# Optimization experiments

Measured on AMD Instinct MI355X. Metric: run time of the kernel, lower is better.

The kernel has to match this reference:

```python
import math
import jax, jax.numpy as jnp
from jax import lax
import numpy as np

D_MODEL = 1024
BATCH = 16
SEQ = 256
DEPTH = 4
DEC_BATCH = 4
DEC_SEQ = 2048
PAST_LEN = 512

GRID_W = 64
HEAD_DIM = 64
GROUP_W = D_MODEL // 4
N_HEADS_GRP = GROUP_W // HEAD_DIM
DA_SUB = HEAD_DIM // 2
CONV_K = 3
MLA_Q_RANK = 256
MLA_KV_RANK = 128
MLA_NOPE = 64
MLA_ROPE = 32
MLA_V = 64
MLA_SCALE = (MLA_NOPE + MLA_ROPE) ** -0.5
NA_WIN_H = 8
NA_WIN_W = 16
NA_COL_BLOCK = 16
NA_BAND_W = 2 * NA_WIN_W
ROPE_BASE = 10000.0
Q_BLOCK = 128
EPS = 1e-6
NEG_INF = -1e30
IN_SIZES = (GROUP_W,) * 8 + (MLA_Q_RANK, MLA_KV_RANK, MLA_ROPE, GROUP_W) + (GROUP_W,) * 4
D_IN = sum(IN_SIZES)


def rms_norm(x, g):
    xf = x.astype(jnp.float32)
    y = xf * lax.rsqrt(jnp.mean(xf * xf, axis=-1, keepdims=True) + EPS)
    return (y * g.astype(jnp.float32)).astype(x.dtype)


def adaln(cvec, w, b):
    m = jax.nn.silu(cvec) @ w + b
    return jnp.split(m, 3, axis=-1)


def in_projection(x, shift, scale, norm_g, w_in):
    h = rms_norm(x, norm_g) * (1.0 + scale) + shift
    u = h @ w_in
    parts, off = [], 0
    for n in IN_SIZES:
        parts.append(u[..., off:off + n])
        off += n
    return parts


def out_projection(ys, zs, w_out):
    y = jnp.concatenate([yb * jax.nn.silu(z) for yb, z in zip(ys, zs)], axis=-1)
    return y @ w_out


def axial_rope_tables(T, rot_dim):
    t = jnp.arange(T)
    rows = (t // GRID_W).astype(jnp.float32)
    cols = (t % GRID_W).astype(jnp.float32)
    half = rot_dim // 2
    inv = 1.0 / (ROPE_BASE ** (jnp.arange(0, half, 2, dtype=jnp.float32) / half))
    ar = rows[:, None] * inv
    ac = cols[:, None] * inv
    ang = jnp.concatenate([ar, ar, ac, ac], axis=-1)
    return jnp.cos(ang), jnp.sin(ang)


def apply_axial_rope(x, cos, sin):
    T, R = cos.shape
    q4 = R // 4
    xs = x.reshape(*x.shape[:-1], 2, 2, q4)
    rot = jnp.stack([-xs[..., 1, :], xs[..., 0, :]], axis=-2).reshape(x.shape)
    bshape = (1, T) + (1,) * (x.ndim - 3) + (R,)
    out = x.astype(jnp.float32) * cos.reshape(bshape) + rot.astype(jnp.float32) * sin.reshape(bshape)
    return out.astype(x.dtype)


def map_query_blocks(fn, *qs):
    bsz, S = qs[0].shape[:2]
    nb = S // Q_BLOCK
    blocks = tuple(jnp.swapaxes(q.reshape(bsz, nb, Q_BLOCK, *q.shape[2:]), 0, 1) for q in qs)
    out = lax.map(lambda blk: fn(*blk), blocks)
    out = jnp.swapaxes(out, 0, 1)
    return out.reshape(bsz, S, *out.shape[3:])


def dense_attend(q, k, v, scale):
    s = jnp.einsum('bqhd,bkhd->bhqk', q, k).astype(jnp.float32) * scale
    p = jax.nn.softmax(s, axis=-1)
    return jnp.einsum('bhqk,bkhe->bqhe', p.astype(v.dtype), v)


def diff_lambda(lam_vecs, lam_init):
    lv = lam_vecs.astype(jnp.float32)
    return jnp.exp(jnp.sum(lv[0] * lv[1])) - jnp.exp(jnp.sum(lv[2] * lv[3])) + lam_init


def diff_attend(q, k, v, lam, lam_init, subln_g):
    s = jnp.einsum('bqhcd,bkhcd->bchqk', q, k).astype(jnp.float32) * (DA_SUB ** -0.5)
    p = jax.nn.softmax(s, axis=-1)
    attn = p[:, 0] - lam * p[:, 1]
    o = jnp.einsum('bhqk,bkhe->bqhe', attn.astype(v.dtype), v)
    return rms_norm(o, subln_g) * (1.0 - lam_init)


def short_conv(u, w):
    return lax.conv_general_dilated(
        u, w[:, None, :], window_strides=(1,), padding=[(CONV_K // 2, CONV_K // 2)],
        dimension_numbers=('NWC', 'WIO', 'NWC'), feature_group_count=u.shape[-1])


def mla_compress(cq, ckv, p):
    bsz, T = cq.shape[:2]
    q = (rms_norm(cq, p['mla_q_norm_g']) @ p['mla_w_uq']).reshape(bsz, T, N_HEADS_GRP, MLA_NOPE + MLA_ROPE)
    return q[..., :MLA_NOPE], q[..., MLA_NOPE:], rms_norm(ckv, p['mla_kv_norm_g'])


def mla_expand(ckv_n, w_ukv):
    bsz, K = ckv_n.shape[:2]
    kv = (ckv_n @ w_ukv).reshape(bsz, K, N_HEADS_GRP, MLA_NOPE + MLA_V)
    return kv[..., :MLA_NOPE], kv[..., MLA_NOPE:]


def mla_attend(qn, qp, kn, kp, v):
    s = (jnp.einsum('bqhd,bkhd->bhqk', qn, kn)
         + jnp.einsum('bqhr,bkr->bhqk', qp, kp)).astype(jnp.float32) * MLA_SCALE
    p = jax.nn.softmax(s, axis=-1)
    return jnp.einsum('bhqk,bkhe->bqhe', p.astype(v.dtype), v)


def neighbourhood_attend(q, k, v, ctx_k, ctx_v, rpb):
    bsz, T, H, d = q.shape
    rows = T // GRID_W
    wr = min(NA_WIN_H, rows)
    ncb = GRID_W // NA_COL_BLOCK
    r = np.arange(rows)
    row_idx = np.clip(r - wr // 2, 0, rows - wr)[:, None] + np.arange(wr)
    j = np.arange(ncb)
    band_start = np.clip(j * NA_COL_BLOCK - NA_WIN_W // 2, 0, GRID_W - NA_BAND_W)
    col_idx = band_start[:, None] + np.arange(NA_BAND_W)
    qcol = j[:, None] * NA_COL_BLOCK + np.arange(NA_COL_BLOCK)
    win_start = np.clip(qcol - NA_WIN_W // 2, 0, GRID_W - NA_WIN_W)
    col_mask = ((col_idx[:, None, :] >= win_start[:, :, None])
                & (col_idx[:, None, :] < win_start[:, :, None] + NA_WIN_W))
    dy = row_idx - r[:, None] + NA_WIN_H - 1
    dx = np.clip(col_idx[:, None, :] - qcol[:, :, None] + NA_WIN_W - 1, 0, 2 * NA_WIN_W - 2)
    bias = rpb[:, dy[:, None, None, :, None], dx[None, :, :, None, :]].astype(jnp.float32)
    bias = jnp.where(col_mask[None, None, :, :, None, :], bias, NEG_INF)
    bias = bias.transpose(1, 2, 0, 3, 4, 5).reshape(rows, ncb, H, NA_COL_BLOCK, wr * NA_BAND_W)

    qg = q.reshape(bsz, rows, ncb, NA_COL_BLOCK, H, d)
    ri = row_idx[:, None, :, None]
    ci = col_idx[None, :, None, :]

    def gather_band(a):
        g = a.reshape(bsz, rows, GRID_W, H, d)[:, ri, ci]
        return g.transpose(0, 1, 2, 5, 3, 4, 6).reshape(bsz, rows, ncb, H, wr * NA_BAND_W, d)

    kb = gather_band(k)
    vb = gather_band(v)
    scale = d ** -0.5
    s_loc = jnp.einsum('brjqhd,brjhkd->brjhqk', qg, kb).astype(jnp.float32) * scale + bias[None]
    s_ctx = jnp.einsum('brjqhd,blhd->brjhql', qg, ctx_k).astype(jnp.float32) * scale
    p = jax.nn.softmax(jnp.concatenate([s_loc, s_ctx], axis=-1), axis=-1)
    k_loc = wr * NA_BAND_W
    o = (jnp.einsum('brjhqk,brjhkd->brjqhd', p[..., :k_loc].astype(v.dtype), vb)
         + jnp.einsum('brjhql,blhd->brjqhd', p[..., k_loc:].astype(v.dtype), ctx_v))
    return o.reshape(bsz, T, H, d)


def context_layer(x, mod, p, lam_init):
    bsz, L, _ = x.shape
    H = N_HEADS_GRP
    shift, scale, gate = mod
    (aq, ak, av, az, bb, bc, bh, bz, cq, ckv, ckpe, cz, dq, dk, dv, dz) = in_projection(
        x, shift, scale, p['norm_g'], p['w_in'])
    aq = aq.reshape(bsz, L, H, 2, DA_SUB)
    ak = ak.reshape(bsz, L, H, 2, DA_SUB)
    av = av.reshape(bsz, L, H, HEAD_DIM)
    lam = diff_lambda(p['da_lambda'], lam_init)
    ya = map_query_blocks(lambda qb: diff_attend(qb, ak, av, lam, lam_init, p['da_subln_g']), aq)
    yb = bb * short_conv(bc * bh, p['conv_w'])
    qn, qp, ckv_n = mla_compress(cq, ckv, p)
    kn, vc = mla_expand(ckv_n, p['mla_w_ukv'])
    yc = map_query_blocks(lambda a, b: mla_attend(a, b, kn, ckpe, vc), qn, qp)
    dq = dq.reshape(bsz, L, H, HEAD_DIM)
    dk = dk.reshape(bsz, L, H, HEAD_DIM)
    dv = dv.reshape(bsz, L, H, HEAD_DIM)
    yd = map_query_blocks(lambda qb: dense_attend(qb, dk, dv, HEAD_DIM ** -0.5), dq)
    y = out_projection([ya.reshape(bsz, L, GROUP_W), yb, yc.reshape(bsz, L, GROUP_W), yd.reshape(bsz, L, GROUP_W)],
                       [az, bz, cz, dz], p['w_out'])
    x = x + gate * y
    return x, (ak.reshape(bsz, L, H, HEAD_DIM), av, ckv_n, ckpe, dk, dv)


def latent_layer(x, mod, p, lam_init, ctx):
    bsz, T, _ = x.shape
    H = N_HEADS_GRP
    ctx_ak, ctx_av, ctx_ckv, ctx_kpe, ctx_dk, ctx_dv = ctx
    L = ctx_ak.shape[1]
    shift, scale, gate = mod
    (aq, ak, av, az, bb, bc, bh, bz, cq, ckv, ckpe, cz, dq, dk, dv, dz) = in_projection(
        x, shift, scale, p['norm_g'], p['w_in'])
    cos_a, sin_a = axial_rope_tables(T, DA_SUB)
    aq = apply_axial_rope(aq.reshape(bsz, T, H, 2, DA_SUB), cos_a, sin_a)
    ak = apply_axial_rope(ak.reshape(bsz, T, H, 2, DA_SUB), cos_a, sin_a)
    k_all = jnp.concatenate([ctx_ak.reshape(bsz, L, H, 2, DA_SUB), ak], axis=1)
    v_all = jnp.concatenate([ctx_av, av.reshape(bsz, T, H, HEAD_DIM)], axis=1)
    lam = diff_lambda(p['da_lambda'], lam_init)
    ya = map_query_blocks(lambda qb: diff_attend(qb, k_all, v_all, lam, lam_init, p['da_subln_g']), aq)
    yb = bb * short_conv(bc * bh, p['conv_w'])
    cos_c, sin_c = axial_rope_tables(T, MLA_ROPE)
    qn, qp, ckv_n = mla_compress(cq, ckv, p)
    qp = apply_axial_rope(qp, cos_c, sin_c)
    kp_all = jnp.concatenate([ctx_kpe, apply_axial_rope(ckpe, cos_c, sin_c)], axis=1)
    kn, vc = mla_expand(jnp.concatenate([ctx_ckv, ckv_n], axis=1), p['mla_w_ukv'])
    yc = map_query_blocks(lambda a, b: mla_attend(a, b, kn, kp_all, vc), qn, qp)
    yd = neighbourhood_attend(dq.reshape(bsz, T, H, HEAD_DIM), dk.reshape(bsz, T, H, HEAD_DIM),
                              dv.reshape(bsz, T, H, HEAD_DIM), ctx_dk, ctx_dv, p['na_rpb'])
    y = out_projection([ya.reshape(bsz, T, GROUP_W), yb, yc.reshape(bsz, T, GROUP_W), yd.reshape(bsz, T, GROUP_W)],
                       [az, bz, cz, dz], p['w_out'])
    return x + gate * y


def setup_inputs(seed: int = 0) -> dict:
    key = jax.random.key(seed)
    ks = jax.random.split(key, 24)
    H = N_HEADS_GRP

    def nrm(k, shape, s):
        return jax.random.normal(k, shape, jnp.float32) * s

    return {
        'x_prompt': nrm(ks[0], (BATCH, SEQ, D_MODEL), 1.0),
        'x_sample': nrm(ks[1], (DEC_BATCH, DEC_SEQ, D_MODEL), 1.0),
        'cache_a_k': nrm(ks[2], (DEC_BATCH, DEPTH, PAST_LEN, H, HEAD_DIM), 1.0),
        'cache_a_v': nrm(ks[3], (DEC_BATCH, DEPTH, PAST_LEN, H, HEAD_DIM), 1.0),
        'cache_c_kv': nrm(ks[4], (DEC_BATCH, DEPTH, PAST_LEN, MLA_KV_RANK), 1.0),
# ... rest of the reference not shown
```

## Files before the change

### kernel.hip

```cpp
#include <hip/hip_runtime.h>
#include <hip/hip_cooperative_groups.h>
#include <stdint.h>
#include <stdio.h>
namespace cg = cooperative_groups;

#ifndef MEGA
#define MEGA 1
#endif
#ifndef FUSE_N
#define FUSE_N 0
#endif
#ifndef REPEAT_MASK
#define REPEAT_MASK 0
#endif

#define DI __device__ __forceinline__
#define LAS __attribute__((address_space(3)))
#define GAS __attribute__((address_space(1)))
typedef unsigned short bf16_t;
typedef short bf16x8 __attribute__((ext_vector_type(8)));
typedef short s16x4 __attribute__((ext_vector_type(4)));
typedef float f32x16 __attribute__((ext_vector_type(16)));
typedef float f32x4 __attribute__((ext_vector_type(4)));
typedef float f32x2 __attribute__((ext_vector_type(2)));
// ... 756 lines not shown
#pragma unroll
                        for (int j = 0; j < 8; ++j) v[j] = siluf(v[j]);
                        st8t(up, v, bsrc);
                    } else if constexpr (CLS == 4) {
                        st8t(up, v, bsrc);
                    } else if constexpr (CLS == 5) {
                        float ss = 0.f;
#pragma unroll
                        for (int j = 0; j < 8; ++j) ss += v[j] * v[j];
                        ss += shx(ss, 16); ss += shx(ss, 32);
                        if (fq == 0) __hip_atomic_store((unsigned*)(SSQ + (size_t)r * 8 + (c32 - 64)), __float_as_uint(ss), __ATOMIC_RELAXED, __HIP_MEMORY_SCOPE_AGENT);
                        st8wtt(up, v, bsrc);
                    } else if constexpr (CLS == 7) {
#pragma unroll
                        for (int j = 0; j < 8; ++j) v[j] *= SC_D;
                        st8t(up, v, bsrc);
                    } else if constexpr (CLS == 8) {
                        if (!lat) sf8t(out + O_SDK + srow * 256 + (c32 - 92) * 32 + fq2 * 8, v, bsrc);
                        st8t(up, v, bsrc);
                    } else if constexpr (CLS == 9) {
                        if (!lat) sf8t(out + O_SDV + srow * 256 + (c32 - 100) * 32 + fq2 * 8, v, bsrc);
                        st8t(up, v, bsrc);
                    } else if constexpr (CLS == 10) {
                        if (lat) rope8(v, t, fq); else sf8t(out + O_SKPE + srow * 32 + fq2 * 8, v, bsrc);
                        bf16_t* kr = KC + (size_t)r2 * KCS + 64 + fq2 * 8;
                        const u32x4 w = pack8t(v, bsrc);
#pragma unroll
                        for (int h = 0; h < 4; ++h) *(u32x4*)(kr + h * 160) = w;
                    }
                    asm volatile("" ::: "memory");
                }
        }
    }
    template <int BJ>
    DI void half(const pg8::f32x4 (&acc)[2][2][4][2], const pg8::Unit& u, int wr, int wc, int fr, int fq) const {
        const int c32 = u.pn * 8 + BJ * 4 + wc;
        if (c32 < 8) rows<0, BJ>(acc, u, wr, wc, fr, fq, c32);
        else if (c32 < 16) rows<1, BJ>(acc, u, wr, wc, fr, fq, c32);
        else if (c32 < 24) rows<2, BJ>(acc, u, wr, wc, fr, fq, c32);
        else if (c32 < 32 || (c32 >= 56 && c32 < 64) || (c32 >= 76 && c32 < 84) || (c32 >= 108 && c32 < 116)) rows<3, BJ>(acc, u, wr, wc, fr, fq, c32);
        else if (c32 < 56) rows<4, BJ>(acc, u, wr, wc, fr, fq, c32);
        else if (c32 < 72) rows<5, BJ>(acc, u, wr, wc, fr, fq, c32);
        else if (c32 < 76) rows<6, BJ>(acc, u, wr, wc, fr, fq, c32);
        else if (c32 < 92) rows<7, BJ>(acc, u, wr, wc, fr, fq, c32);
        else if (c32 < 100) rows<8, BJ>(acc, u, wr, wc, fr, fq, c32);
        else if (c32 < 108) rows<9, BJ>(acc, u, wr, wc, fr, fq, c32);
        else if (c32 == 116) rows<10, BJ>(acc, u, wr, wc, fr, fq, c32);
    }
    DI void operator()(const pg8::f32x4 (&acc)[2][2][4][2], const pg8::Unit& u, int wr, int wc, int fr, int fq) const {
        asm volatile("" : "+v"(fr), "+v"(fq));
        half<0>(acc, u, wr, wc, fr, fq);
        half<1>(acc, u, wr, wc, fr, fq);
    }
};


DI void store16_wt(void* p, f32x4 v) { asm volatile("global_store_dwordx4 %0, %1, off sc1\n\ts_nop 1" :: "v"(p), "v"(v)); }
DI void dep_signal(unsigned* ctr) {
    asm volatile("s_waitcnt vmcnt(0)" ::: "memory");
    __syncthreads();
    if (tidx() == 0) (void)__hip_atomic_fetch_add(ctr, 1u, __ATOMIC_RELAXED, __HIP_MEMORY_SCOPE_AGENT);
}
DI void dep_wait(unsigned* ctr, unsigned target) {
    if (tidx() == 0) {
        unsigned sp = 0;
        while (__hip_atomic_load(ctr, __ATOMIC_RELAXED, __HIP_MEMORY_SCOPE_AGENT) < target) {
            __builtin_amdgcn_s_sleep(2);
            if (++sp > (1u << 22)) break;
        }
        __builtin_amdgcn_fence(__ATOMIC_ACQUIRE, "agent");
        asm volatile("s_waitcnt vmcnt(0)" ::: "memory");
    }
    __syncthreads();
}

struct EpiP3G {
    static constexpr bool PERM = true, AFTER_DRAIN = false;
    const Params* pp; int layer;
    DI void operator()(const pg8::f32x4 (&acc)[2][2][4][2], const pg8::Unit& u, int wr, int wc, int fr, int fq) const {
        asm volatile("" : "+v"(fr), "+v"(fq));
        const float* const x0c = pp->in[0]; const float* const x0l = pp->in[1]; float* const out = pp->out; const float* const mod = (const float*)(pp->ws + WS_MOD);
        const int mi = (u.pm < 16) ? 0 : 1 + ((u.pm - 16) >> 3);
        const float* gate = mod + (size_t)(layer * 5 + mi) * 3072 + 2048;
#pragma unroll
        for (int bj = 0; bj < 2; ++bj) {
            const int c8 = u.pn * 256 + bj * 128 + wc * 32 + fq * 8;
            const f32x4 g0 = *(const f32x4*)(gate + c8), g1 = *(const f32x4*)(gate + c8 + 4);
#pragma unroll
            for (int ai = 0; ai < 2; ++ai)
#pragma unroll
                for (int m = 0; m < 4; ++m) {
                    const int r = u.pm * 256 + ai * 128 + wr * 64 + m * 16 + fr;
                    bf16_t* const xb = (bf16_t*)(pp->ws + WS_XB) + (size_t)r * DM + c8;
                    f32x4 a, b;
                    if (layer == 0) {
                        const float* xin = (r < NCTX) ? x0c + (size_t)r * DM : x0l + (size_t)(r - NCTX) * DM;
                        a = *(const f32x4*)(xin + c8); b = *(const f32x4*)(xin + c8 + 4);
                    } else {
                        const u32x4 xv = *(const u32x4*)xb;
                        a = (f32x4){bf2f(xv[0] & 0xffffu), bf2f(xv[0] >> 16), bf2f(xv[1] & 0xffffu), bf2f(xv[1] >> 16)};
                        b = (f32x4){bf2f(xv[2] & 0xffffu), bf2f(xv[2] >> 16), bf2f(xv[3] & 0xffffu), bf2f(xv[3] >> 16)};
                    }
                    a = a + g0 * acc[ai][bj][m][0]; b = b + g1 * acc[ai][bj][m][1];
                    if (layer + 1 < DEPTH) {
                        u32x4 wv = {pk2(a[0], a[1]), pk2(a[2], a[3]), pk2(b[0], b[1]), pk2(b[2], b[3])};
                        *(u32x4*)xb = wv;
                    } else {
                        *(f32x4*)(out + (size_t)r * DM + c8) = a;
                        *(f32x4*)(out + (size_t)r * DM + c8 + 4) = b;
                    }
                }
        }
    }
};

struct ARowPlain { const bf16_t* base; int ld; DI const bf16_t* row(int m) const { return base + (size_t)m * ld; } };

struct EpiP1 {
    bf16_t* U; bf16_t* KC; float* SSQ; const float* rope; float* out; const float* gkv; int l;
    DI void operator()(int m, int c32, float* v) const {
        const bool lat = (m >= NCTX);
        const int t = (m - NCTX) & 2047;
        const size_t srow = lat ? 0 : ((size_t)((m >> 8) * 4 + l) * 256 + (m & 255));
        bf16_t* urow = U + (size_t)m * USTR + c32 * 32;
        if (c32 < 8) {
            if (lat) rope32(v, rope, t);
#pragma unroll
            for (int j = 0; j < 32; ++j) v[j] *= SC_A;
            store_bf16x32(urow, v);
        } else if (c32 < 16) {
            if (lat) rope32(v, rope, t); else store_f32x32(out + O_SAK + srow * 256 + (c32 - 8) * 32, v);
            store_bf16x32(urow, v);
        } else if (c32 < 24) {
            if (!lat) store_f32x32(out + O_SAV + srow * 256 + (c32 - 16) * 32, v);
            store_bf16x32(urow, v);
        } else if (c32 < 32 || (c32 >= 56 && c32 < 64) || (c32 >= 76 && c32 < 84) || (c32 >= 108 && c32 < 116)) {
#pragma unroll
            for (int j = 0; j < 32; ++j) v[j] = siluf(v[j]);
            store_bf16x32(urow, v);
        } else if (c32 < 56) {
            store_bf16x32(urow, v);
        } else if (c32 < 72) {
            float ss = 0.f;
#pragma unroll
            for (int j = 0; j < 32; ++j) ss += v[j] * v[j];
            SSQ[(size_t)m * 8 + (c32 - 64)] = ss;
            store_bf16x32(urow, v);
        } else if (c32 < 76) {
            float ss = 0.f;
#pragma unroll
            for (int j = 0; j < 32; ++j) ss += v[j] * v[j];
            ss += shx(ss, 1);
            ss += shx(ss, 2);
            const float r = rsqrtf(ss * (1.f / 128.f) + eps_());
            const float* gp = gkv + (c32 - 72) * 32;
#pragma unroll
            for (int j = 0; j < 32; ++j) v[j] = v[j] * r * gp[j];
            if (!lat) store_f32x32(out + O_SCKV + srow * 128 + (c32 - 72) * 32, v);
            store_bf16x32(urow, v);
        } else if (c32 < 92) {
#pragma unroll
            for (int j = 0; j < 32; ++j) v[j] *= SC_D;
            store_bf16x32(urow, v);
        } else if (c32 < 100) {
            if (!lat) store_f32x32(out + O_SDK + srow * 256 + (c32 - 92) * 32, v);
            store_bf16x32(urow, v);
        } else if (c32 < 108) {
            if (!lat) store_f32x32(out + O_SDV + srow * 256 + (c32 - 100) * 32, v);
            store_bf16x32(urow, v);
        } else if (c32 == 116) {
            if (lat) rope32(v, rope, t); else store_f32x32(out + O_SKPE + srow * 32, v);
            bf16_t* kr = KC + (size_t)m * KCS + 64;
#pragma unroll
            for (int h = 0; h < 4; ++h) store_bf16x32(kr + h * 160, v);
        }
    }
};

struct P1Order {
    int G, c; unsigned* dep;
    DI bool next(int i, pg8::Unit& u) const {
        const int L = i * G + c;
        if (L < 96) { u.pm = L >> 1; u.pn = 8 + (L & 1); return true; }
        const int L2 = L - 96;
        if (L2 >= 624) return false;
        constexpr int nM = 48, nN = 13, nwg = 624, NX = 8, WG = 8;
        int wgid = L2; { const int q = nwg / NX, xcd = wgid % NX, off = wgid / NX; wgid = xcd * q + off; }
        const int nig = WG * nN, gid = wgid / nig, fm = gid * WG, gsz = (nM - fm) < WG ? (nM - fm) : WG;
        u.pm = fm + ((wgid % nig) % gsz);
        const int pn = (wgid % nig) / gsz;
        u.pn = pn < 8 ? pn : pn + 2;
        return true;
    }
    DI void a_ready(const pg8::Unit&) const {}
// ... 104 lines not shown
            const int pm = c >> 1;
            dep_wait(dep + pm, 2u);
            pg8::Gemm g{U + (size_t)pm * 256 * USTR + U_CQ, (const bf16_t*)(P.ws + WS_WUQ) + (size_t)layer * 384 * 256, 256, 512, 256, USTR};
            OneUnit S{c & 1};
            EpiQG E{&P, pm * 256, (LAS const float*)(lds + EpiP1G::ROPE_LDS)};
            pg8::gemm_phase<EpiQG, OneUnit, true, false>(lds, g, S, E);
        } else {
            const bf16_t* A; bf16_t* dst; int lda;
            if (c < 192) {
                const int pm = (c - 96) >> 1;
                dep_wait(dep + pm, 2u);
                A = U + (size_t)pm * 256 * USTR + U_CKV; lda = USTR; dst = (bf16_t*)(P.ws + WS_KC) + (size_t)pm * 256 * KCS;
            } else {
                const int pq = (c - 192) >> 1, b = pq >> 1, half = pq & 1;
                A = (const bf16_t*)(P.ws + WS_CKVC) + ((size_t)(b * 4 + layer) * 512 + half * 256) * 128; lda = 128;
                dst = (bf16_t*)(P.ws + WS_KCC) + ((size_t)(layer * 4 + b) * 512 + half * 256) * KCS;
            }
            pg8::Gemm g{A, (const bf16_t*)(P.ws + WS_WUKV) + (size_t)layer * 512 * 128, 256, 512, 128, lda};
            OneUnit S{c & 1};
            EpiKVG E{dst};
            pg8::gemm_phase<EpiKVG, OneUnit, true, false>(lds, g, S, E);
        }
    }
}

struct EpiQ {
    bf16_t* QC; const float* SSQ; const float* rope;
    DI void operator()(int m, int c32, float* v) const {
        const f32x4 s0 = *(const f32x4*)(SSQ + (size_t)m * 8), s1 = *(const f32x4*)(SSQ + (size_t)m * 8 + 4);
        const float ss = s0[0] + s0[1] + s0[2] + s0[3] + s1[0] + s1[1] + s1[2] + s1[3];
        const float r = rsqrtf(ss * (1.f / 256.f) + eps_());
#pragma unroll
        for (int j = 0; j < 32; ++j) v[j] *= r;
        if ((c32 % 3) == 2 && m >= NCTX) rope32(v, rope, (m - NCTX) & 2047);
#pragma unroll
        for (int j = 0; j < 32; ++j) v[j] *= SC_C;
        store_bf16x32(QC + (size_t)m * 384 + c32 * 32, v);
    }
};
struct ARowKV {
    const bf16_t* U; const bf16_t* ckvc; int l;
    DI const bf16_t* row(int m) const {
        if (m < NTOK) return U + (size_t)m * USTR + U_CKV;
        const int mm = m - NTOK, b = mm >> 9, t = mm & 511;
        return ckvc + ((size_t)(b * 4 + l) * 512 + t) * 128;
    }
};
struct EpiKV {
    bf16_t* KC; bf16_t* KCC; int l;
    DI void operator()(int m, int c32, float* v) const {
        const int head = c32 >> 2, part = c32 & 3;
        bf16_t* dst;
        if (m < NTOK) dst = KC + (size_t)m * KCS;
        else { const int mm = m - NTOK, b = mm >> 9, t = mm & 511; dst = KCC + ((size_t)(l * 4 + b) * 512 + t) * KCS; }
        dst += head * 160 + (part < 2 ? part * 32 : 96 + (part - 2) * 32);
        store_bf16x32(dst, v);
    }
};
struct AttnDesc {
    const bf16_t* q; int qs;
    const bf16_t* k0; const bf16_t* v0; int ks0, vs0, nt0;
    const bf16_t* k1; const bf16_t* v1; int ks1, vs1;
    int nt;
    bf16_t* out; const bf16_t* sz;
    float lam, oml; const float* subg;
    const float* rpb; int qrow0, rs;
};

template <int MODE, bool FAST>
DI bool attn_unit(const AttnDesc& d, LAS unsigned char* lds, unsigned* qctr, unsigned* pend) {
    constexpr int DQK = (MODE == 1) ? 96 : 64;
    constexpr int NMAP = (MODE == 0) ? 2 : 1;
    constexpr int NKK = DQK / 16;
    constexpr int KSTR = DQK * 2 + 16;
    constexpr int NKC = DQK / 8;
    constexpr int NKL = (64 * NKC + NT - 1) / NT;
    constexpr int KBUF = 64 * KSTR;
    constexpr int VOFF = 2 * 64 * 208;
    constexpr int BOFF = VOFF + 16384;
    constexpr float THR = 6.f;
    const int tid = tidx(), lane = tid & 63, r32 = lane & 31, hh = lane >> 5;
    const int w = __builtin_amdgcn_readfirstlane(tid >> 6);

    const bool nawin = (MODE == 2) && (d.rpb != nullptr);
    auto tokmap = [&](int q) { return nawin ? ((2 * (w >> 2) + (q >> 4)) * 64 + (w & 3) * 16 + (q & 15)) : (w * 32 + q); };
    bf16x8 qf[NKK];
    {
        const bf16_t* qrow = d.q + (size_t)tokmap(r32) * d.qs + hh * 8;
#pragma unroll
        for (int kk = 0; kk < NKK; ++kk) qf[kk] = *(const bf16x8*)(qrow + kk * 16);
    }
    const bool has_bias = nawin;
    if (MODE == 2 && has_bias) {
        LAS float* bt = (LAS float*)(lds + BOFF);
        for (int idx = tid; idx < 15 * 31; idx += NT) bt[(idx / 31) * 32 + (idx % 31)] = d.rpb[idx] * LOG2E;
    }
    float m[NMAP], l[NMAP];
    f32x16 o[NMAP][2];
#pragma unroll
    for (int mp = 0; mp < NMAP; ++mp) {
        m[mp] = NEGBIG; l[mp] = 0.f;
#pragma unroll
        for (int i = 0; i < 16; ++i) { o[mp][0][i] = 0.f; o[mp][1][i] = 0.f; }
    }
    u32x4 kregA[NKL], vregA, kregB[NKL], vregB;
    auto load_tile = [&](int t, u32x4 (&kr)[NKL], u32x4& vr) {
        const bool s0 = t < d.nt0;
        const int tt = s0 ? t : t - d.nt0;
        const int ks = s0 ? d.ks0 : d.ks1, vs = s0 ? d.vs0 : d.vs1;
        const bf16_t* kb = (s0 ? d.k0 : d.k1) + (size_t)tt * 64 * ks;
        const bf16_t* vb = (s0 ? d.v0 : d.v1) + (size_t)tt * 64 * vs;
#pragma unroll
        for (int i = 0; i < NKL; ++i) { const int c = tid + NT * i, row = c / NKC, ch = c % NKC; if (c < 64 * NKC) kr[i] = *(const u32x4*)(kb + (size_t)row * ks + ch * 8); }
        { const int row = tid >> 3, ch = tid & 7; vr = *(const u32x4*)(vb + (size_t)row * vs + ch * 8); }
    };
    auto store_tile = [&](int buf, const u32x4 (&kr)[NKL], const u32x4& vr) {
        LAS unsigned char* kd = lds + buf * KBUF;
        LAS unsigned char* vd = lds + VOFF + buf * 8192;
#pragma unroll
        for (int i = 0; i < NKL; ++i) { const int c = tid + NT * i, row = c / NKC, ch = c % NKC; if (c < 64 * NKC) *(LAS u32x4*)(kd + row * KSTR + ch * 16) = kr[i]; }
        { const int row = tid >> 3, ch = tid & 7; *(LAS u32x4*)(vd + row * 128 + ((ch * 16) ^ (((row >> 1) & 1) << 6))) = vr; }
    };
    const int q4 = (lane & 15) >> 2, p4 = lane & 3, g16 = (lane >> 4) & 1, xs = (q4 >> 1) & 1;
    const int vlane = (4 * hh + q4) * 128 + g16 * 32 + p4 * 8;
    const int rqA = d.qrow0 + 2 * (w >> 2);
    const int rstA = min(max(rqA - 4, 0), 24), rstB = min(max(rqA - 3, 0), 24);
    const int cst = min(max((w & 3) * 16 - 8, 0), 32);

    auto tile_body = [&](int t, int cur) {
        {
            LAS const unsigned char* kb = lds + cur * KBUF;
            LAS const unsigned char* vb = lds + VOFF + cur * 8192;
            bf16x8 kf[2][NKK];
#pragma unroll
            for (int sub = 0; sub < 2; ++sub)
#pragma unroll
                for (int kk = 0; kk < NKK; ++kk) kf[sub][kk] = *(LAS const bf16x8*)(kb + (sub * 32 + r32) * KSTR + kk * 32 + hh * 16);
            bf16x8 vfr[2][2][2];
            auto vread = [&](int sub, int st, int dvb) {
                LAS const unsigned char* va = vb + vlane + (sub * 32 + st * 16) * 128 + ((dvb ^ xs) * 64);
                const s16x4 lo = __builtin_bit_cast(s16x4, __builtin_amdgcn_ds_read_tr16_b64_v4i16((LAS s16x4*)(va)));
                const s16x4 hi = __builtin_bit_cast(s16x4, __builtin_amdgcn_ds_read_tr16_b64_v4i16((LAS s16x4*)(va + 8 * 128)));
                const bf16x8 vf = {lo[0], lo[1], lo[2], lo[3], hi[0], hi[1], hi[2], hi[3]};
                return vf;
            };
#pragma unroll
            for (int st = 0; st < 2; ++st)
#pragma unroll
                for (int dvb = 0; dvb < 2; ++dvb) vfr[0][st][dvb] = vread(0, st, dvb);
            __builtin_amdgcn_sched_barrier(0);
            bf16x8 pf[NMAP][2][2];
#pragma unroll
            for (int mp = 0; mp < NMAP; ++mp) {
                f32x16 s[2];
#pragma unroll
                for (int sub = 0; sub < 2; ++sub) {
#pragma unroll
                    for (int i = 0; i < 16; ++i) s[sub][i] = 0.f;
#pragma unroll
                    for (int k2 = 0; k2 < NKK / NMAP; ++k2) {
                        const int kk = mp * (NKK / NMAP) + k2;
                        s[sub] = __builtin_amdgcn_mfma_f32_32x32x16_bf16(kf[sub][kk], qf[kk], s[sub], 0, 0, 0);
                    }
                }
                if constexpr (FAST) {
                    float ps0 = 0.f, ps1 = 0.f, ps2 = 0.f, ps3 = 0.f;
#pragma unroll
                    for (int sub = 0; sub < 2; ++sub)
#pragma unroll
                        for (int i = 0; i < 16; i += 4) {
                            const float p0 = __builtin_amdgcn_exp2f(s[sub][i]), p1 = __builtin_amdgcn_exp2f(s[sub][i + 1]);
                            const float p2 = __builtin_amdgcn_exp2f(s[sub][i + 2]), p3 = __builtin_amdgcn_exp2f(s[sub][i + 3]);
                            s[sub][i] = p0; s[sub][i + 1] = p1; s[sub][i + 2] = p2; s[sub][i + 3] = p3;
                            ps0 += p0; ps1 += p1; ps2 += p2; ps3 += p3;
                        }
                    l[mp] += (ps0 + ps1) + (ps2 + ps3);
                } else {
                float mx = s[0][0];
#pragma unroll
                for (int i = 1; i < 16; ++i) mx = fmaxf(mx, s[0][i]);
#pragma unroll
                for (int i = 0; i < 16; ++i) mx = fmaxf(mx, s[1][i]);
                mx = half_swap_max(mx);
                const float mnew = fmaxf(m[mp], mx);
                if (__any((mnew - m[mp]) > THR)) {
                    const float alpha = __builtin_amdgcn_exp2f(m[mp] - mnew);
#pragma unroll
                    for (int i = 0; i < 16; ++i) { o[mp][0][i] *= alpha; o[mp][1][i] *= alpha; }
                    l[mp] *= alpha;
                    m[mp] = mnew;
                }
                float ps = 0.f;
#pragma unroll
                for (int sub = 0; sub < 2; ++sub)
#pragma unroll
                    for (int i = 0; i < 16; ++i) { const float p = __builtin_amdgcn_exp2f(s[sub][i] - m[mp]); s[sub][i] = p; ps += p; }
                l[mp] += ps;
                }
#pragma unroll
                for (int sub = 0; sub < 2; ++sub)
#pragma unroll
                    for (int st = 0; st < 2; ++st) {
                        u32x4 pw = {pk2(s[sub][8 * st], s[sub][8 * st + 1]), pk2(s[sub][8 * st + 2], s[sub][8 * st + 3]),
                                    pk2(s[sub][8 * st + 4], s[sub][8 * st + 5]), pk2(s[sub][8 * st + 6], s[sub][8 * st + 7])};
                        pf[mp][sub][st] = __builtin_bit_cast(bf16x8, pw);
                    }
            }
#pragma unroll
            for (int st = 0; st < 2; ++st)
#pragma unroll
                for (int dvb = 0; dvb < 2; ++dvb) vfr[1][st][dvb] = vread(1, st, dvb);
#pragma unroll
            for (int sub = 0; sub < 2; ++sub)
#pragma unroll
                for (int st = 0; st < 2; ++st)
#pragma unroll
                    for (int dvb = 0; dvb < 2; ++dvb) {
#pragma unroll
                        for (int mp = 0; mp < NMAP; ++mp) o[mp][dvb] = __builtin_amdgcn_mfma_f32_32x32x16_bf16(vfr[sub][st][dvb], pf[mp][sub][st], o[mp][dvb], 0, 0, 0);
                    }
        }
    };
    auto local_body = [&](int t, int cur) {
        const int krow = d.rs + (t - d.nt0);
        if (krow >= rstA && krow < rstB + 8) {
            LAS const unsigned char* kb = lds + cur * KBUF;
            LAS const unsigned char* vb = lds + VOFF + cur * 8192;
            bf16x8 kf1[NKK];
#pragma unroll
            for (int kk = 0; kk < NKK; ++kk) kf1[kk] = *(LAS const bf16x8*)(kb + (cst + r32) * KSTR + kk * 32 + hh * 16);
            bf16x8 vf1[2][2];
#pragma unroll
            for (int st = 0; st < 2; ++st)
#pragma unroll
                for (int dvb = 0; dvb < 2; ++dvb) {
                    LAS const unsigned char* va = vb + vlane + (cst + st * 16) * 128 + ((dvb ^ xs) * 64);
                    const s16x4 lo = __builtin_bit_cast(s16x4, __builtin_amdgcn_ds_read_tr16_b64_v4i16((LAS s16x4*)(va)));
                    const s16x4 hi = __builtin_bit_cast(s16x4, __builtin_amdgcn_ds_read_tr16_b64_v4i16((LAS s16x4*)(va + 8 * 128)));
                    vf1[st][dvb] = (bf16x8){lo[0], lo[1], lo[2], lo[3], hi[0], hi[1], hi[2], hi[3]};
                }
            __builtin_amdgcn_sched_barrier(0);
            f32x16 s1;
#pragma unroll
            for (int i = 0; i < 16; ++i) s1[i] = 0.f;
#pragma unroll
            for (int kk = 0; kk < NKK; ++kk) s1 = __builtin_amdgcn_mfma_f32_32x32x16_bf16(kf1[kk], qf[kk], s1, 0, 0, 0);
            {
                const int rql = rqA + (r32 >> 4), qcl = (w & 3) * 16 + (r32 & 15);
                const int rstl = min(max(rql - 4, 0), 24), wstl = min(max(qcl - 8, 0), 48);
                const bool rowok = (krow >= rstl) && (krow < rstl + 8);
                int kofs = rowok ? (cst + 4 * hh - wstl) : 4096;
                int bidx = (rowok ? (krow - rql + 7) : 0) * 32 + cst + 4 * hh - qcl + 15;
                asm volatile("" : "+v"(kofs), "+v"(bidx));
                LAS const float* bt = (LAS const float*)(lds + BOFF) + bidx;
#pragma unroll
                for (int i = 0; i < 16; ++i) {
                    const int kci = (i & 3) + 8 * (i >> 2);
                    const bool inw = (unsigned)(kci + kofs) < 16u;
                    s1[i] = inw ? s1[i] + bt[kci] : NEGBIG;
                }
            }
            if constexpr (FAST) {
                float ps0 = 0.f, ps1 = 0.f, ps2 = 0.f, ps3 = 0.f;
#pragma unroll
                for (int i = 0; i < 16; i += 4) {
                    const float p0 = __builtin_amdgcn_exp2f(s1[i]), p1 = __builtin_amdgcn_exp2f(s1[i + 1]);
                    const float p2 = __builtin_amdgcn_exp2f(s1[i + 2]), p3 = __builtin_amdgcn_exp2f(s1[i + 3]);
                    s1[i] = p0; s1[i + 1] = p1; s1[i + 2] = p2; s1[i + 3] = p3;
                    ps0 += p0; ps1 += p1; ps2 += p2; ps3 += p3;
                }
                l[0] += (ps0 + ps1) + (ps2 + ps3);
            } else {
                float mx = s1[0];
#pragma unroll
                for (int i = 1; i < 16; ++i) mx = fmaxf(mx, s1[i]);
                mx = half_swap_max(mx);
                const float mnew = fmaxf(m[0], mx);
                if (__any((mnew - m[0]) > THR)) {
                    const float alpha = __builtin_amdgcn_exp2f(m[0] - mnew);
#pragma unroll
                    for (int i = 0; i < 16; ++i) { o[0][0][i] *= alpha; o[0][1][i] *= alpha; }
                    l[0] *= alpha;
                    m[0] = mnew;
                }
                float ps = 0.f;
#pragma unroll
                for (int i = 0; i < 16; ++i) { const float p = __builtin_amdgcn_exp2f(s1[i] - m[0]); s1[i] = p; ps += p; }
                l[0] += ps;
            }
#pragma unroll
            for (int st = 0; st < 2; ++st) {
                u32x4 pw = {pk2(s1[8 * st], s1[8 * st + 1]), pk2(s1[8 * st + 2], s1[8 * st + 3]), pk2(s1[8 * st + 4], s1[8 * st + 5]), pk2(s1[8 * st + 6], s1[8 * st + 7])};
                const bf16x8 pfr = __builtin_bit_cast(bf16x8, pw);
#pragma unroll
                for (int dvb = 0; dvb < 2; ++dvb) o[0][dvb] = __builtin_amdgcn_mfma_f32_32x32x16_bf16(vf1[st][dvb], pfr, o[0][dvb], 0, 0, 0);
            }
        }
    };
    auto tile_any = [&](int t, int cur) { if (MODE == 2 && nawin && t >= d.nt0) local_body(t, cur); else tile_body(t, cur); };
    load_tile(0, kregA, vregA);
    if (d.nt > 1) load_tile(1, kregB, vregB);
    store_tile(0, kregA, vregA);
    __syncthreads();
    if (pend != nullptr && tid == 0) (void)__hip_atomic_fetch_add(pend, 1u, __ATOMIC_RELAXED, __HIP_MEMORY_SCOPE_AGENT);
    for (int t = 0; t < d.nt; t += 2) {
        if (t + 2 < d.nt) load_tile(t + 2, kregA, vregA);
        tile_any(t, 0);
        if (t + 1 < d.nt) store_tile(1, kregB, vregB);
        __syncthreads();
        if (t + 1 < d.nt) {
            if (t + 3 < d.nt) load_tile(t + 3, kregB, vregB);
            tile_any(t + 1, 1);
            if (t + 2 < d.nt) store_tile(0, kregA, vregA);
            __syncthreads();
        }
    }
    int nxt_item = 0;
    if (qctr != nullptr && tid == 0) nxt_item = (int)atomicAdd(qctr, 1u);
    u32x4 zv4[4];
#pragma unroll
    for (int i = 0; i < 4; ++i) { const int idx = lane + 64 * i, row = idx >> 3, ch = idx & 7; zv4[i] = *(const u32x4*)(d.sz + (size_t)tokmap(row) * USTR + ch * 8); }
    float y[2][16];
    {
        float inv[NMAP];
#pragma unroll
        for (int mp = 0; mp < NMAP; ++mp) {
            const float lt = half_swap_sum(l[mp]);
            if (FAST) { if (__any(!(lt > 1e-30f && lt < 1e30f)) && lane == 0) *(LAS volatile unsigned*)(lds + LDS_CTLOFF + 32) = 1u; }
            inv[mp] = 1.f / lt;
        }
        if (MODE == 0) {
            float ss = 0.f;
#pragma unroll
            for (int dvb = 0; dvb < 2; ++dvb)
#pragma unroll
                for (int i = 0; i < 16; ++i) { const float v = o[0][dvb][i] * inv[0] - d.lam * (o[NMAP - 1][dvb][i] * inv[NMAP - 1]); y[dvb][i] = v; ss += v * v; }
            ss = half_swap_sum(ss);
            const float r = rsqrtf(ss * (1.f / 64.f) + eps_()) * d.oml;
#pragma unroll
            for (int dvb = 0; dvb < 2; ++dvb)
#pragma unroll
                for (int i = 0; i < 16; ++i) y[dvb][i] *= r * d.subg[dvb * 32 + crow(i, hh)];
        } else {
#pragma unroll
            for (int dvb = 0; dvb < 2; ++dvb)
#pragma unroll
                for (int i = 0; i < 16; ++i) y[dvb][i] = o[0][dvb][i] * inv[0];
        }
    }
    LAS bf16_t* stg = (LAS bf16_t*)(lds + w * 32 * 144);
#pragma unroll
    for (int dvb = 0; dvb < 2; ++dvb)
#pragma unroll
        for (int i = 0; i < 16; ++i) stg[r32 * 72 + dvb * 32 + crow(i, hh)] = (bf16_t)(pk2(y[dvb][i], 0.f) & 0xffffu);
    __builtin_amdgcn_s_waitcnt(0xc07f);
#pragma unroll
    for (int i = 0; i < 4; ++i) {
        const int idx = lane + 64 * i, row = idx >> 3, ch = idx & 7;
        const u32x4 ov = *(LAS const u32x4*)((LAS const unsigned char*)stg + row * 144 + ch * 16);
        const u32x4 zv = zv4[i];
        u32x4 rv;
#pragma unroll
        for (int j = 0; j < 4; ++j) {
            const float a0 = bf2f(ov[j] & 0xffffu) * bf2f(zv[j] & 0xffffu), a1 = bf2f(ov[j] >> 16) * bf2f(zv[j] >> 16);
            rv[j] = pk2(a0, a1);
        }
        asm volatile("global_store_dwordx4 %0, %1, off sc1\n\ts_nop 1" :: "v"(d.out + (size_t)tokmap(row) * DM + ch * 8), "v"(rv) : "memory");
    }
    if (qctr != nullptr && tid == 0) *(LAS volatile int*)(lds + LDS_CTLOFF + 16) = nxt_item;
    __syncthreads();
    if (FAST) return *(LAS volatile unsigned*)(lds + LDS_CTLOFF + 32) == 0u;
    return true;
}

DI void conv_item(const Params& P, int layer, int tile) {
    const bf16_t* U = (const bf16_t*)(P.ws + WS_U);
    bf16_t* YG = (bf16_t*)(P.ws + WS_YG);
    const float* cw = P.in[16] + layer * 3 * 256;
    const int tid = tidx(), ch = tid & 31, gA = tile * 256 + (tid >> 5) * 16;
    float w[3][8];
#pragma unroll
    for (int dd = 0; dd < 3; ++dd) {
        const f32x4 w0 = *(const f32x4*)(cw + dd * 256 + ch * 8), w1 = *(const f32x4*)(cw + dd * 256 + ch * 8 + 4);
#pragma unroll
        for (int j = 0; j < 4; ++j) { w[dd][j] = w0[j]; w[dd][4 + j] = w1[j]; }
    }
    const int L = (gA < NCTX) ? 256 : 2048;
    const int tposA = (gA < NCTX) ? (gA & 255) : ((gA - NCTX) & 2047);
    const bf16_t* ur = U + (size_t)gA * USTR + ch * 8;
    auto prod = [&](u32x4 bc, u32x4 bh, bool ok, float* pr) {
#pragma unroll
        for (int j = 0; j < 4; ++j) {
            pr[2 * j] = ok ? bf2f(bc[j] & 0xffffu) * bf2f(bh[j] & 0xffffu) : 0.f;
            pr[2 * j + 1] = ok ? bf2f(bc[j] >> 16) * bf2f(bh[j] >> 16) : 0.f;
        }
    };
    float pm[8], pc[8];
    {
        const bf16_t* r0 = ur - USTR;
        const u32x4 bcm = *(const u32x4*)(r0 + U_BC), bhm = *(const u32x4*)(r0 + U_BH), bc0 = *(const u32x4*)(ur + U_BC), bh0 = *(const u32x4*)(ur + U_BH);
        prod(bcm, bhm, tposA > 0, pm);
        prod(bc0, bh0, true, pc);
    }
#pragma unroll
    for (int bt = 0; bt < 2; ++bt) {
        u32x4 BC[8], BH[8], BB[8], ZZ[8];
#pragma unroll
        for (int q = 0; q < 8; ++q) {
            const bf16_t* rq = ur + (size_t)(bt * 8 + q) * USTR;
            BB[q] = *(const u32x4*)(rq + U_BB); ZZ[q] = *(const u32x4*)(rq + U_BZ);
            BC[q] = *(const u32x4*)(rq + USTR + U_BC); BH[q] = *(const u32x4*)(rq + USTR + U_BH);
        }
#pragma unroll
        for (int q = 0; q < 8; ++q) {
            const int i = bt * 8 + q;
            float pn[8];
            prod(BC[q], BH[q], tposA + i + 1 < L, pn);
            u32x4 rv;
#pragma unroll
            for (int j = 0; j < 4; ++j) {
                const float a0 = (pm[2 * j] * w[0][2 * j] + pc[2 * j] * w[1][2 * j] + pn[2 * j] * w[2][2 * j]) * bf2f(BB[q][j] & 0xffffu) * bf2f(ZZ[q][j] & 0xffffu);
                const float a1 = (pm[2 * j + 1] * w[0][2 * j + 1] + pc[2 * j + 1] * w[1][2 * j + 1] + pn[2 * j + 1] * w[2][2 * j + 1]) * bf2f(BB[q][j] >> 16) * bf2f(ZZ[q][j] >> 16);
                rv[j] = pk2(a0, a1);
            }
            asm volatile("global_store_dwordx4 %0, %1, off sc1\n\ts_nop 1" :: "v"(YG + (size_t)(gA + i) * DM + 256 + ch * 8), "v"(rv) : "memory");
#pragma unroll
            for (int j = 0; j < 8; ++j) { pm[j] = pc[j]; pc[j] = pn[j]; }
        }
    }
}

constexpr int P2_ATT = 384 + 192 + 48, P2_OUT = 192, P2_ITEMS = P2_ATT + P2_OUT;
DI int rstart(int r) { return min(max(r - 4, 0), 24); }

DI int phaseP2(const Params& P, LAS unsigned char* lds, int layer, int phase_id) {
    const bf16_t* U = (const bf16_t*)(P.ws + WS_U);
    const bf16_t* KC = (const bf16_t*)(P.ws + WS_KC);
    const bf16_t* KCC = (const bf16_t*)(P.ws + WS_KCC);
    const bf16_t* QC = (const bf16_t*)(P.ws + WS_QC);
    bf16_t* YG = (bf16_t*)(P.ws + WS_YG);
    unsigned* ctr = (unsigned*)(P.ws + WS_CTL) + CW_QUEUE + 64 * phase_id;
    LAS volatile int* sitem = (LAS volatile int*)(lds + LDS_CTLOFF + 16);
    const float* lamp = (const float*)(P.ws + WS_LAM) + layer * 2;
    unsigned* dep = (unsigned*)(P.ws + WS_CTL) + CW_DEP + 64 * (phase_id & 31);
    int first_tail = 0;
    unsigned* pend = nullptr;
    if (tidx() == 0) *sitem = (int)atomicAdd(ctr, 1u);
    for (;;) {
        __syncthreads();
        const int item = *sitem;
// ... 276 lines not shown
```

Baseline: 1.126 ms.

## Revert neighbourhood-attention window tiling and batch residual loads in output epilogue

The 2-D neighbourhood attention path goes back to mapping each wave to 32 consecutive query columns of one grid row. It runs the normal two-sub-tile score pass on key rows inside that row's window, masks everything outside the 16-wide window and adds the relative bias. This drops the dedicated 2x16 query-block local body, which computed only a 32-key slice per tile, so masked tiles now do full 64-key MFMA and softmax work. The output-projection epilogue now issues all eight residual loads for a column block before doing the gated adds and stores, which raises memory-level parallelism at the cost of more live registers.

```diff
diff --git a/kernel.hip b/kernel.hip
--- a/kernel.hip
+++ b/kernel.hip
@@ -862,34 +862,51 @@
         const float* const x0c = pp->in[0]; const float* const x0l = pp->in[1]; float* const out = pp->out; const float* const mod = (const float*)(pp->ws + WS_MOD);
         const int mi = (u.pm < 16) ? 0 : 1 + ((u.pm - 16) >> 3);
         const float* gate = mod + (size_t)(layer * 5 + mi) * 3072 + 2048;
+        const int rbase = u.pm * 256 + wr * 64 + fr;
+        bf16_t* const XBp = (bf16_t*)(pp->ws + WS_XB);
 #pragma unroll
         for (int bj = 0; bj < 2; ++bj) {
             const int c8 = u.pn * 256 + bj * 128 + wc * 32 + fq * 8;
             const f32x4 g0 = *(const f32x4*)(gate + c8), g1 = *(const f32x4*)(gate + c8 + 4);
-#pragma unroll
-            for (int ai = 0; ai < 2; ++ai)
-#pragma unroll
-                for (int m = 0; m < 4; ++m) {
-                    const int r = u.pm * 256 + ai * 128 + wr * 64 + m * 16 + fr;
-                    bf16_t* const xb = (bf16_t*)(pp->ws + WS_XB) + (size_t)r * DM + c8;
-                    f32x4 a, b;
-                    if (layer == 0) {
-                        const float* xin = (r < NCTX) ? x0c + (size_t)r * DM : x0l + (size_t)(r - NCTX) * DM;
-                        a = *(const f32x4*)(xin + c8); b = *(const f32x4*)(xin + c8 + 4);
-                    } else {
-                        const u32x4 xv = *(const u32x4*)xb;
-                        a = (f32x4){bf2f(xv[0] & 0xffffu), bf2f(xv[0] >> 16), bf2f(xv[1] & 0xffffu), bf2f(xv[1] >> 16)};
-                        b = (f32x4){bf2f(xv[2] & 0xffffu), bf2f(xv[2] >> 16), bf2f(xv[3] & 0xffffu), bf2f(xv[3] >> 16)};
+            if (layer == 0) {
+                const float* xin0 = (u.pm < 16) ? x0c + (size_t)rbase * DM : x0l + (size_t)(rbase - NCTX) * DM;
+                f32x4 xa[2][4], xq[2][4];
+#pragma unroll
+                for (int ai = 0; ai < 2; ++ai)
+#pragma unroll
+                    for (int m = 0; m < 4; ++m) { const float* xp = xin0 + (size_t)(ai * 128 + m * 16) * DM + c8; xa[ai][m] = *(const f32x4*)xp; xq[ai][m] = *(const f32x4*)(xp + 4); }
+#pragma unroll
+                for (int ai = 0; ai < 2; ++ai)
+#pragma unroll
+                    for (int m = 0; m < 4; ++m) {
+                        const f32x4 a = xa[ai][m] + g0 * acc[ai][bj][m][0], b = xq[ai][m] + g1 * acc[ai][bj][m][1];
+                        u32x4 wv = {pk2(a[0], a[1]), pk2(a[2], a[3]), pk2(b[0], b[1]), pk2(b[2], b[3])};
+                        *(u32x4*)(XBp + (size_t)(rbase + ai * 128 + m * 16) * DM + c8) = wv;
                     }
-                    a = a + g0 * acc[ai][bj][m][0]; b = b + g1 * acc[ai][bj][m][1];
-                    if (layer + 1 < DEPTH) {
-                        u32x4 wv = {pk2(a[0], a[1]), pk2(a[2], a[3]), pk2(b[0], b[1]), pk2(b[2], b[3])};
-                        *(u32x4*)xb = wv;
-                    } else {
-                        *(f32x4*)(out + (size_t)r * DM + c8) = a;
-                        *(f32x4*)(out + (size_t)r * DM + c8 + 4) = b;
+            } else {
+                u32x4 xv[2][4];
+#pragma unroll
+                for (int ai = 0; ai < 2; ++ai)
+#pragma unroll
+                    for (int m = 0; m < 4; ++m) xv[ai][m] = *(const u32x4*)(XBp + (size_t)(rbase + ai * 128 + m * 16) * DM + c8);
+#pragma unroll
+                for (int ai = 0; ai < 2; ++ai)
+#pragma unroll
+                    for (int m = 0; m < 4; ++m) {
+                        const u32x4 w4 = xv[ai][m];
+                        f32x4 a = {bf2f(w4[0] & 0xffffu), bf2f(w4[0] >> 16), bf2f(w4[1] & 0xffffu), bf2f(w4[1] >> 16)};
+                        f32x4 b = {bf2f(w4[2] & 0xffffu), bf2f(w4[2] >> 16), bf2f(w4[3] & 0xffffu), bf2f(w4[3] >> 16)};
+                        a = a + g0 * acc[ai][bj][m][0]; b = b + g1 * acc[ai][bj][m][1];
+                        const size_t ro = (size_t)(rbase + ai * 128 + m * 16) * DM + c8;
+                        if (layer + 1 < DEPTH) {
+                            u32x4 wv = {pk2(a[0], a[1]), pk2(a[2], a[3]), pk2(b[0], b[1]), pk2(b[2], b[3])};
+                            *(u32x4*)(XBp + ro) = wv;
+                        } else {
+                            *(f32x4*)(out + ro) = a;
+                            *(f32x4*)(out + ro + 4) = b;
+                        }
                     }
-                }
+            }
         }
     }
 };
@@ -1160,15 +1177,13 @@
     const int tid = tidx(), lane = tid & 63, r32 = lane & 31, hh = lane >> 5;
     const int w = __builtin_amdgcn_readfirstlane(tid >> 6);
 
-    const bool nawin = (MODE == 2) && (d.rpb != nullptr);
-    auto tokmap = [&](int q) { return nawin ? ((2 * (w >> 2) + (q >> 4)) * 64 + (w & 3) * 16 + (q & 15)) : (w * 32 + q); };
     bf16x8 qf[NKK];
     {
-        const bf16_t* qrow = d.q + (size_t)tokmap(r32) * d.qs + hh * 8;
+        const bf16_t* qrow = d.q + (size_t)(w * 32 + r32) * d.qs + hh * 8;
 #pragma unroll
         for (int kk = 0; kk < NKK; ++kk) qf[kk] = *(const bf16x8*)(qrow + kk * 16);
     }
-    const bool has_bias = nawin;
+    const bool has_bias = (MODE == 2) && (d.rpb != nullptr);
     if (MODE == 2 && has_bias) {
         LAS float* bt = (LAS float*)(lds + BOFF);
         for (int idx = tid; idx < 15 * 31; idx += NT) bt[(idx / 31) * 32 + (idx % 31)] = d.rpb[idx] * LOG2E;
@@ -1201,12 +1216,14 @@
     };
     const int q4 = (lane & 15) >> 2, p4 = lane & 3, g16 = (lane >> 4) & 1, xs = (q4 >> 1) & 1;
     const int vlane = (4 * hh + q4) * 128 + g16 * 32 + p4 * 8;
-    const int rqA = d.qrow0 + 2 * (w >> 2);
-    const int rstA = min(max(rqA - 4, 0), 24), rstB = min(max(rqA - 3, 0), 24);
-    const int cst = min(max((w & 3) * 16 - 8, 0), 32);
+    const int rq = d.qrow0 + (w >> 1), qc = (w & 1) * 32 + r32;
+    const int rst = min(max(rq - 4, 0), 24), wst = min(max(qc - 8, 0), 48);
 
     auto tile_body = [&](int t, int cur) {
-        {
+        bool valid = true;
+        int dy = 0;
+        if (MODE == 2 && has_bias && t >= d.nt0) { const int krow = d.rs + (t - d.nt0); valid = (krow >= rst) && (krow < rst + 8); dy = krow - rq + 7; }
+        if (valid) {
             LAS const unsigned char* kb = lds + cur * KBUF;
             LAS const unsigned char* vb = lds + VOFF + cur * 8192;
             bf16x8 kf[2][NKK];
@@ -1241,6 +1258,19 @@
                         s[sub] = __builtin_amdgcn_mfma_f32_32x32x16_bf16(kf[sub][kk], qf[kk], s[sub], 0, 0, 0);
                     }
                 }
+                if (MODE == 2 && has_bias && t >= d.nt0) {
+                    int kofs = 4 * hh - wst, bidx = dy * 32 + 4 * hh - qc + 15;
+                    asm volatile("" : "+v"(kofs), "+v"(bidx));
+                    LAS const float* bt = (LAS const float*)(lds + BOFF) + bidx;
+#pragma unroll
+                    for (int sub = 0; sub < 2; ++sub)
+#pragma unroll
+                        for (int i = 0; i < 16; ++i) {
+                            const int kci = sub * 32 + (i & 3) + 8 * (i >> 2);
+                            const bool inw = (unsigned)(kci + kofs) < 16u;
+                            s[sub][i] = inw ? s[sub][i] + bt[kci] : NEGBIG;
+                        }
+                }
                 if constexpr (FAST) {
                     float ps0 = 0.f, ps1 = 0.f, ps2 = 0.f, ps3 = 0.f;
 #pragma unroll
@@ -1299,83 +1329,6 @@
                     }
         }
     };
-    auto local_body = [&](int t, int cur) {
-        const int krow = d.rs + (t - d.nt0);
-        if (krow >= rstA && krow < rstB + 8) {
-            LAS const unsigned char* kb = lds + cur * KBUF;
-            LAS const unsigned char* vb = lds + VOFF + cur * 8192;
-            bf16x8 kf1[NKK];
-#pragma unroll
-            for (int kk = 0; kk < NKK; ++kk) kf1[kk] = *(LAS const bf16x8*)(kb + (cst + r32) * KSTR + kk * 32 + hh * 16);
-            bf16x8 vf1[2][2];
-#pragma unroll
-            for (int st = 0; st < 2; ++st)
-#pragma unroll
-                for (int dvb = 0; dvb < 2; ++dvb) {
-                    LAS const unsigned char* va = vb + vlane + (cst + st * 16) * 128 + ((dvb ^ xs) * 64);
-                    const s16x4 lo = __builtin_bit_cast(s16x4, __builtin_amdgcn_ds_read_tr16_b64_v4i16((LAS s16x4*)(va)));
-                    const s16x4 hi = __builtin_bit_cast(s16x4, __builtin_amdgcn_ds_read_tr16_b64_v4i16((LAS s16x4*)(va + 8 * 128)));
-                    vf1[st][dvb] = (bf16x8){lo[0], lo[1], lo[2], lo[3], hi[0], hi[1], hi[2], hi[3]};
-                }
-            __builtin_amdgcn_sched_barrier(0);
-            f32x16 s1;
-#pragma unroll
-            for (int i = 0; i < 16; ++i) s1[i] = 0.f;
-#pragma unroll
-            for (int kk = 0; kk < NKK; ++kk) s1 = __builtin_amdgcn_mfma_f32_32x32x16_bf16(kf1[kk], qf[kk], s1, 0, 0, 0);
-            {
-                const int rql = rqA + (r32 >> 4), qcl = (w & 3) * 16 + (r32 & 15);
-                const int rstl = min(max(rql - 4, 0), 24), wstl = min(max(qcl - 8, 0), 48);
-                const bool rowok = (krow >= rstl) && (krow < rstl + 8);
-                int kofs = rowok ? (cst + 4 * hh - wstl) : 4096;
-                int bidx = (rowok ? (krow - rql + 7) : 0) * 32 + cst + 4 * hh - qcl + 15;
-                asm volatile("" : "+v"(kofs), "+v"(bidx));
-                LAS const float* bt = (LAS const float*)(lds + BOFF) + bidx;
-#pragma unroll
-                for (int i = 0; i < 16; ++i) {
-                    const int kci = (i & 3) + 8 * (i >> 2);
-                    const bool inw = (unsigned)(kci + kofs) < 16u;
-                    s1[i] = inw ? s1[i] + bt[kci] : NEGBIG;
-                }
-            }
-            if constexpr (FAST) {
-                float ps0 = 0.f, ps1 = 0.f, ps2 = 0.f, ps3 = 0.f;
-#pragma unroll
-                for (int i = 0; i < 16; i += 4) {
-                    const float p0 = __builtin_amdgcn_exp2f(s1[i]), p1 = __builtin_amdgcn_exp2f(s1[i + 1]);
-                    const float p2 = __builtin_amdgcn_exp2f(s1[i + 2]), p3 = __builtin_amdgcn_exp2f(s1[i + 3]);
-                    s1[i] = p0; s1[i + 1] = p1; s1[i + 2] = p2; s1[i + 3] = p3;
-                    ps0 += p0; ps1 += p1; ps2 += p2; ps3 += p3;
-                }
-                l[0] += (ps0 + ps1) + (ps2 + ps3);
-            } else {
-                float mx = s1[0];
-#pragma unroll
-                for (int i = 1; i < 16; ++i) mx = fmaxf(mx, s1[i]);
-                mx = half_swap_max(mx);
-                const float mnew = fmaxf(m[0], mx);
-                if (__any((mnew - m[0]) > THR)) {
-                    const float alpha = __builtin_amdgcn_exp2f(m[0] - mnew);
-#pragma unroll
-                    for (int i = 0; i < 16; ++i) { o[0][0][i] *= alpha; o[0][1][i] *= alpha; }
-                    l[0] *= alpha;
-                    m[0] = mnew;
-                }
-                float ps = 0.f;
-#pragma unroll
-                for (int i = 0; i < 16; ++i) { const float p = __builtin_amdgcn_exp2f(s1[i] - m[0]); s1[i] = p; ps += p; }
-                l[0] += ps;
-            }
-#pragma unroll
-            for (int st = 0; st < 2; ++st) {
-                u32x4 pw = {pk2(s1[8 * st], s1[8 * st + 1]), pk2(s1[8 * st + 2], s1[8 * st + 3]), pk2(s1[8 * st + 4], s1[8 * st + 5]), pk2(s1[8 * st + 6], s1[8 * st + 7])};
-                const bf16x8 pfr = __builtin_bit_cast(bf16x8, pw);
-#pragma unroll
-                for (int dvb = 0; dvb < 2; ++dvb) o[0][dvb] = __builtin_amdgcn_mfma_f32_32x32x16_bf16(vf1[st][dvb], pfr, o[0][dvb], 0, 0, 0);
-            }
-        }
-    };
-    auto tile_any = [&](int t, int cur) { if (MODE == 2 && nawin && t >= d.nt0) local_body(t, cur); else tile_body(t, cur); };
     load_tile(0, kregA, vregA);
     if (d.nt > 1) load_tile(1, kregB, vregB);
     store_tile(0, kregA, vregA);
@@ -1383,12 +1336,12 @@
     if (pend != nullptr && tid == 0) (void)__hip_atomic_fetch_add(pend, 1u, __ATOMIC_RELAXED, __HIP_MEMORY_SCOPE_AGENT);
     for (int t = 0; t < d.nt; t += 2) {
         if (t + 2 < d.nt) load_tile(t + 2, kregA, vregA);
-        tile_any(t, 0);
+        tile_body(t, 0);
         if (t + 1 < d.nt) store_tile(1, kregB, vregB);
         __syncthreads();
         if (t + 1 < d.nt) {
             if (t + 3 < d.nt) load_tile(t + 3, kregB, vregB);
-            tile_any(t + 1, 1);
+            tile_body(t + 1, 1);
             if (t + 2 < d.nt) store_tile(0, kregA, vregA);
             __syncthreads();
         }
@@ -1397,7 +1350,7 @@
     if (qctr != nullptr && tid == 0) nxt_item = (int)atomicAdd(qctr, 1u);
     u32x4 zv4[4];
 #pragma unroll
-    for (int i = 0; i < 4; ++i) { const int idx = lane + 64 * i, row = idx >> 3, ch = idx & 7; zv4[i] = *(const u32x4*)(d.sz + (size_t)tokmap(row) * USTR + ch * 8); }
+    for (int i = 0; i < 4; ++i) { const int idx = lane + 64 * i, row = idx >> 3, ch = idx & 7; zv4[i] = *(const u32x4*)(d.sz + (size_t)(w * 32 + row) * USTR + ch * 8); }
     float y[2][16];
     {
         float inv[NMAP];
@@ -1443,7 +1396,7 @@
             const float a0 = bf2f(ov[j] & 0xffffu) * bf2f(zv[j] & 0xffffu), a1 = bf2f(ov[j] >> 16) * bf2f(zv[j] >> 16);
             rv[j] = pk2(a0, a1);
         }
-        asm volatile("global_store_dwordx4 %0, %1, off sc1\n\ts_nop 1" :: "v"(d.out + (size_t)tokmap(row) * DM + ch * 8), "v"(rv) : "memory");
+        asm volatile("global_store_dwordx4 %0, %1, off sc1\n\ts_nop 1" :: "v"(d.out + (size_t)(w * 32 + row) * DM + ch * 8), "v"(rv) : "memory");
     }
     if (qctr != nullptr && tid == 0) *(LAS volatile int*)(lds + LDS_CTLOFF + 16) = nxt_item;
     __syncthreads();
```

New measurement: 1.110 ms. About the same (-1.4%).
